# Optimization experiments

Hardware: AMD Instinct MI355X
Metric: run time of the kernel (lower is better)

The kernel has to match this reference:

```python
"""Hybrid streaming-encoder residual block (Hymba-style parallel head groups).

Per layer (post-LN with DeepNorm residual scaling):
  proj = h @ w_in  -> columns split into [S5 channels | diff-attn q | k | v]
  mixer A: S5 diagonal complex state-space layer (groups of 16 channels -> 64-dim complex state), GELU + GLU
  mixer B: differential attention (two softmax maps, difference weights the values) with T5 relative bias
           and a block-causal chunk mask (chunks of CHUNK frames)
  h = LayerNorm(alpha*h + concat(A, B) @ w_out)
  h = LayerNorm(alpha*h + ConvGatedMLP(h))   (causal depthwise conv width 3 on the gate branch)
Input x: (BATCH, SEQ, D_MODEL) float32.  Output: (BATCH, SEQ, D_MODEL).
"""
import math
import jax, jax.numpy as jnp
from jax import lax

D_MODEL = 4096
BATCH = 1
SEQ = 8192
DEPTH = 1

CHUNK = 64
MIX_WIDTH = D_MODEL
SSM_WIDTH = MIX_WIDTH // 2
SSM_GROUP = 16
SSM_GROUPS = SSM_WIDTH // SSM_GROUP
SSM_STATE = 64
ATT_QK_DIM = 128
ATT_V_DIM = 2 * ATT_QK_DIM
ATT_WIDTH = MIX_WIDTH - SSM_WIDTH
ATT_HEADS = ATT_WIDTH // ATT_V_DIM
QK_WIDTH = ATT_HEADS * 2 * ATT_QK_DIM
IN_WIDTH = SSM_WIDTH + 2 * QK_WIDTH + ATT_WIDTH
D_FF = ((8 * D_MODEL // 3 + 255) // 256) * 256
CONV_WIDTH = 3
REL_BUCKETS = 32
REL_MAX_DIST = 128
Q_BLOCK = 128
ALPHA = (2 * DEPTH) ** 0.25
BETA = (8 * DEPTH) ** -0.25
LN_EPS = 1e-5
NEG_INF = -1e30


def layer_norm(x, g, b):
    xf = x.astype(jnp.float32)
    mu = jnp.mean(xf, axis=-1, keepdims=True)
    xc = xf - mu
    var = jnp.mean(xc * xc, axis=-1, keepdims=True)
    return (xc * lax.rsqrt(var + LN_EPS) * g.astype(jnp.float32) + b.astype(jnp.float32)).astype(x.dtype)


def ssm_mixer(u, log_step, lam_re, lam_im, b_re, b_im, c_re, c_im, d_skip, w_glu, b_glu):
    f32 = jnp.float32
    bsz, seq, _ = u.shape
    ug = u.reshape(bsz, seq, SSM_GROUPS, SSM_GROUP).astype(f32)
    step = jnp.exp(log_step.astype(f32))[:, None]
    lr = lam_re.astype(f32)
    li = lam_im.astype(f32)
    mag = jnp.exp(lr * step)
    ab_re = mag * jnp.cos(li * step)
    ab_im = mag * jnp.sin(li * step)
    den = lr * lr + li * li
    nr = ab_re - 1.0
    ni = ab_im
    z_re = (nr * lr + ni * li) / den
    z_im = (ni * lr - nr * li) / den
    br = b_re.astype(f32)
    bi = b_im.astype(f32)
    bb_re = z_re[..., None] * br - z_im[..., None] * bi
    bb_im = z_re[..., None] * bi + z_im[..., None] * br
    bu_re = jnp.einsum('bsgh,gnh->bsgn', ug, bb_re)
    bu_im = jnp.einsum('bsgh,gnh->bsgn', ug, bb_im)
    a_re = jnp.broadcast_to(ab_re, bu_re.shape)
    a_im = jnp.broadcast_to(ab_im, bu_im.shape)

    def combine(e1, e2):
        a1r, a1i, b1r, b1i = e1
        a2r, a2i, b2r, b2i = e2
        return (a2r * a1r - a2i * a1i,
                a2r * a1i + a2i * a1r,
                a2r * b1r - a2i * b1i + b2r,
                a2r * b1i + a2i * b1r + b2i)

    _, _, h_re, h_im = lax.associative_scan(combine, (a_re, a_im, bu_re, bu_im), axis=1)
    y = (jnp.einsum('ghn,bsgn->bsgh', c_re.astype(f32), h_re)
         - jnp.einsum('ghn,bsgn->bsgh', c_im.astype(f32), h_im))
    y = y + d_skip.astype(f32).reshape(SSM_GROUPS, SSM_GROUP) * ug
    y = jax.nn.gelu(y.reshape(bsz, seq, SSM_WIDTH).astype(u.dtype))
    return y * jax.nn.sigmoid(y @ w_glu + b_glu)


def t5_bucket(rel):
    half = REL_BUCKETS // 2
    max_exact = half // 2
    ret = jnp.where(rel > 0, half, 0)
    n = jnp.abs(rel)
    nf = jnp.maximum(n, 1).astype(jnp.float32)
    large = max_exact + (jnp.log(nf / max_exact) / math.log(REL_MAX_DIST / max_exact)
                         * (half - max_exact)).astype(jnp.int32)
    large = jnp.minimum(large, half - 1)
    return ret + jnp.where(n < max_exact, n, large)


def diff_attention(q, k, v, rel_bias, lam_q1, lam_k1, lam_q2, lam_k2, subln_g, lambda_init):
    f32 = jnp.float32
    bsz, seq = q.shape[0], q.shape[1]
    nb = seq // Q_BLOCK
    scale = ATT_QK_DIM ** -0.5
    lam = (jnp.exp(jnp.sum(lam_q1.astype(f32) * lam_k1.astype(f32)))
           - jnp.exp(jnp.sum(lam_q2.astype(f32) * lam_k2.astype(f32))) + lambda_init)
    kt = k.transpose(0, 2, 3, 1, 4)
    vt = v.transpose(0, 2, 1, 3)
    qb = (q * scale).reshape(bsz, nb, Q_BLOCK, ATT_HEADS, 2, ATT_QK_DIM).transpose(1, 0, 3, 4, 2, 5)
    kpos = jnp.arange(seq)

    def block(args):
        qblk, bidx = args
        qpos = bidx * Q_BLOCK + jnp.arange(Q_BLOCK)
        rel = kpos[None, :] - qpos[:, None]
        bias = rel_bias[t5_bucket(rel)].transpose(2, 0, 1).astype(f32)
        visible = (kpos[None, :] // CHUNK) <= (qpos[:, None] // CHUNK)
        s = jnp.einsum('bhcqd,bhckd->bhcqk', qblk, kt).astype(f32) + bias[None, :, None]
        s = jnp.where(visible, s, NEG_INF)
        p = jax.nn.softmax(s, axis=-1)
        attn = p[:, :, 0] - lam * p[:, :, 1]
        return jnp.einsum('bhqk,bhkd->bhqd', attn.astype(v.dtype), vt)

    o = lax.map(block, (qb, jnp.arange(nb)))
    o = o.transpose(1, 0, 3, 2, 4).reshape(bsz, seq, ATT_HEADS, ATT_V_DIM).astype(f32)
    o = o * lax.rsqrt(jnp.mean(o * o, axis=-1, keepdims=True) + LN_EPS) * subln_g.astype(f32)
    o = o * (1.0 - lambda_init)
    return o.reshape(bsz, seq, ATT_WIDTH).astype(v.dtype)


def conv_ffn(h, w_up, conv_w, conv_b, w_down):
    seq = h.shape[1]
    up = h @ w_up
    a, g = jnp.split(up, 2, axis=-1)
    gp = jnp.pad(g, ((0, 0), (CONV_WIDTH - 1, 0), (0, 0)))
    gc = conv_b
    for j in range(CONV_WIDTH):
        gc = gc + gp[:, j:j + seq] * conv_w[j]
    return (jax.nn.silu(gc) * a) @ w_down


def setup_inputs(seed: int = 0) -> dict:
    key = jax.random.key(seed)
    ks = jax.random.split(key, 32)
    f32 = jnp.float32
    L = DEPTH
    nrm = lambda k, shp, s: jax.random.normal(k, shp, f32) * s
    x = nrm(ks[0], (BATCH, SEQ, D_MODEL), 1.0)
    col_scale = jnp.concatenate([jnp.ones((SSM_WIDTH + 2 * QK_WIDTH,), f32),
                                 jnp.full((ATT_WIDTH,), BETA, f32)])
    w_in = nrm(ks[1], (L, D_MODEL, IN_WIDTH), D_MODEL ** -0.5) * col_scale
    ssm_log_step = jax.random.uniform(ks[2], (L, SSM_GROUPS), f32, math.log(1e-3), math.log(1e-1))
    ssm_lambda_re = -0.5 + nrm(ks[3], (L, SSM_GROUPS, SSM_STATE), 0.01)
    ssm_lambda_im = jnp.broadcast_to(math.pi * jnp.arange(SSM_STATE, dtype=f32), (L, SSM_GROUPS, SSM_STATE)) \
        + nrm(ks[4], (L, SSM_GROUPS, SSM_STATE), 0.01)
    ssm_b_re = nrm(ks[5], (L, SSM_GROUPS, SSM_STATE, SSM_GROUP), (2 * SSM_GROUP) ** -0.5)
    ssm_b_im = nrm(ks[6], (L, SSM_GROUPS, SSM_STATE, SSM_GROUP), (2 * SSM_GROUP) ** -0.5)
    ssm_c_re = nrm(ks[7], (L, SSM_GROUPS, SSM_GROUP, SSM_STATE), (2 * SSM_STATE) ** -0.5)
    ssm_c_im = nrm(ks[8], (L, SSM_GROUPS, SSM_GROUP, SSM_STATE), (2 * SSM_STATE) ** -0.5)
    ssm_d = nrm(ks[9], (L, SSM_WIDTH), 1.0)
    ssm_w_glu = nrm(ks[10], (L, SSM_WIDTH, SSM_WIDTH), SSM_WIDTH ** -0.5)
    ssm_b_glu = nrm(ks[11], (L, SSM_WIDTH), 0.02)
    att_lambda_q1 = nrm(ks[12], (L, ATT_QK_DIM), 0.1)
    att_lambda_k1 = nrm(ks[13], (L, ATT_QK_DIM), 0.1)
    att_lambda_q2 = nrm(ks[14], (L, ATT_QK_DIM), 0.1)
    att_lambda_k2 = nrm(ks[15], (L, ATT_QK_DIM), 0.1)
    att_subln_g = 1.0 + nrm(ks[16], (L, ATT_V_DIM), 0.02)
    rel_bias = nrm(ks[17], (REL_BUCKETS, ATT_HEADS), 0.5)
    w_out = nrm(ks[18], (L, MIX_WIDTH, D_MODEL), MIX_WIDTH ** -0.5 * BETA)
    ln1_g = 1.0 + nrm(ks[19], (L, D_MODEL), 0.02)
    ln1_b = nrm(ks[20], (L, D_MODEL), 0.02)
    ffn_w_up = nrm(ks[21], (L, D_MODEL, 2 * D_FF), D_MODEL ** -0.5)
    ffn_conv_w = nrm(ks[22], (L, CONV_WIDTH, D_FF), CONV_WIDTH ** -0.5)
    ffn_conv_b = nrm(ks[23], (L, D_FF), 0.02)
    ffn_w_down = nrm(ks[24], (L, D_FF, D_MODEL), D_FF ** -0.5 * BETA)
    ln2_g = 1.0 + nrm(ks[25], (L, D_MODEL), 0.02)
    ln2_b = nrm(ks[26], (L, D_MODEL), 0.02)
    return {'x': x, 'w_in': w_in, 'ssm_log_step': ssm_log_step, 'ssm_lambda_re': ssm_lambda_re,
            'ssm_lambda_im': ssm_lambda_im, 'ssm_b_re': ssm_b_re, 'ssm_b_im': ssm_b_im,
            'ssm_c_re': ssm_c_re, 'ssm_c_im': ssm_c_im, 'ssm_d': ssm_d, 'ssm_w_glu': ssm_w_glu,
            'ssm_b_glu': ssm_b_glu, 'att_lambda_q1': att_lambda_q1, 'att_lambda_k1': att_lambda_k1,
            'att_lambda_q2': att_lambda_q2, 'att_lambda_k2': att_lambda_k2, 'att_subln_g': att_subln_g,
            'rel_bias': rel_bias, 'w_out': w_out, 'ln1_g': ln1_g, 'ln1_b': ln1_b,
            'ffn_w_up': ffn_w_up, 'ffn_conv_w': ffn_conv_w, 'ffn_conv_b': ffn_conv_b,
            'ffn_w_down': ffn_w_down, 'ln2_g': ln2_g, 'ln2_b': ln2_b}


def reference(x, w_in, ssm_log_step, ssm_lambda_re, ssm_lambda_im, ssm_b_re, ssm_b_im,
              ssm_c_re, ssm_c_im, ssm_d, ssm_w_glu, ssm_b_glu, att_lambda_q1, att_lambda_k1,
              att_lambda_q2, att_lambda_k2, att_subln_g, rel_bias, w_out, ln1_g, ln1_b,
              ffn_w_up, ffn_conv_w, ffn_conv_b, ffn_w_down, ln2_g, ln2_b):
    h = x
    bsz, seq = x.shape[0], x.shape[1]
    for l in range(DEPTH):
        lambda_init = 0.8 - 0.6 * math.exp(-0.3 * l)
        proj = h @ w_in[l]
        u, q, k, v = jnp.split(proj, [SSM_WIDTH, SSM_WIDTH + QK_WIDTH, SSM_WIDTH + 2 * QK_WIDTH], axis=-1)
        q = q.reshape(bsz, seq, ATT_HEADS, 2, ATT_QK_DIM)
        k = k.reshape(bsz, seq, ATT_HEADS, 2, ATT_QK_DIM)
        v = v.reshape(bsz, seq, ATT_HEADS, ATT_V_DIM)
        y_ssm = ssm_mixer(u, ssm_log_step[l], ssm_lambda_re[l], ssm_lambda_im[l], ssm_b_re[l],
                          ssm_b_im[l], ssm_c_re[l], ssm_c_im[l], ssm_d[l], ssm_w_glu[l], ssm_b_glu[l])
        y_att = diff_attention(q, k, v, rel_bias, att_lambda_q1[l], att_lambda_k1[l],
                               att_lambda_q2[l], att_lambda_k2[l], att_subln_g[l], lambda_init)
        mix = jnp.concatenate([y_ssm, y_att], axis=-1) @ w_out[l]
        h = layer_norm(ALPHA * h + mix, ln1_g[l], ln1_b[l])
        ff = conv_ffn(h, ffn_w_up[l], ffn_conv_w[l], ffn_conv_b[l], ffn_w_down[l])
        h = layer_norm(ALPHA * h + ff, ln2_g[l], ln2_b[l])
    return h
```

## Files before the change

### kernel.hip

```cpp
#include <hip/hip_runtime.h>
#include <hip/hip_cooperative_groups.h>
#include <cstdio>
namespace cg = cooperative_groups;
#include <hip/hip_runtime.h>
namespace pg8 {
#define PG8_LAS __attribute__((address_space(3)))
typedef unsigned short bf16_t;
typedef short bf16x8 __attribute__((ext_vector_type(8)));
typedef float f32x4 __attribute__((ext_vector_type(4)));
typedef unsigned u32x4 __attribute__((ext_vector_type(4)));
constexpr int BM = 256, BK = 64, HALF = 128, HTB = HALF * BK * 2  , STAGE_BYTES = 8 * HTB, NXCD = 8, WGM = 4;

__host__ __device__ __forceinline__ int lds_byte(int r, int c) { const int st = (r >> 4) * 2 + (c >> 5), rr = r & 15, cc = c & 31, ob = rr * 64 + cc * 2; return st * 1024 + (ob ^ (((ob >> 9) & 1) << 5)); }
__host__ __device__ __forceinline__ void stage_rc(int b, int& R, int& C) { const int st = b / 1024, sb = b % 1024, swz = sb ^ (((sb >> 9) & 1) << 5); R = (st >> 1) * 16 + swz / 64; C = (st & 1) * 32 + (swz % 64) / 2; }
__host__ __device__ __forceinline__ int perm32(int rho) { const int n = rho >> 4, i = rho & 15; return 8 * (i >> 2) + 4 * n + (i & 3); }

struct Unit { int pm, pn; };
struct Gemm { const bf16_t* A; const bf16_t* Bt; int M, N, K; };

struct StaticOrder {
    int nM, nN, nwg, G, c;
    __host__ __device__ void init(int M, int N, int G_, int c_) { nM = M / BM; nN = N / BM; nwg = nM * nN; G = G_; c = c_; }
    __host__ __device__ bool next(int i, Unit& u) const {
        const long L = (long)i * G + c; if (L >= nwg) return false;
        int wgid = (int)L; { const int q = nwg / NXCD, r = nwg % NXCD, xcd = wgid % NXCD, off = wgid / NXCD; wgid = (xcd < r ? xcd * (q + 1) : r * (q + 1) + (xcd - r) * q) + off; }
        const int nig = WGM * nN, gid = wgid / nig, fm = gid * WGM, gsz = (nM - fm) < WGM ? (nM - fm) : WGM;
        u.pm = fm + ((wgid % nig) % gsz); u.pn = (wgid % nig) / gsz; return true;
    }
    __device__ __forceinline__ void a_ready(const Unit&) const {}
    __device__ __forceinline__ void done(const Unit&) const {}
};
__device__ __forceinline__ unsigned cvt_pk_bf16(float lo, float hi) { unsigned r; asm volatile("v_cvt_pk_bf16_f32 %0, %1, %2" : "=v"(r) : "v"(lo), "v"(hi)); return r; }
template <class Epi, class Sched, bool ALIGN_EPI = false, bool SP2 = false>
__device__ __forceinline__ void gemm_phase(PG8_LAS unsigned char* lds, const Gemm g, const Sched& S, const Epi& E) {
    const int tid = threadIdx.x, wid = __builtin_amdgcn_readfirstlane(tid >> 6), lane = tid & 63, wr = wid >> 2, wc = wid & 3, fr = lane & 15, fq = lane >> 4;
    const int K = g.K, nt = K / BK;
    unsigned voffA[2], voffB[2];
#pragma unroll
    for (int i = 0; i < 2; ++i) { int R, C; stage_rc(tid * 16 + i * 8192, R, C); const int Rb = Epi::PERM ? ((R & ~31) + perm32(R & 31)) : R;
        voffA[i] = (unsigned)(R * K + C) * 2u; voffB[i] = (unsigned)(Rb * K + C) * 2u; }
    const size_t kstep = (size_t)(BK * 2);
    const size_t hstep = (size_t)HALF * K * 2;
    const size_t tstep = 2 * hstep;
    const unsigned ldsw = (unsigned)wid * 1024u;
    const int aoff = lds_byte(wr * 64 + fr, fq * 8), boff = lds_byte(wc * 32 + fr, fq * 8);
#define PG8_SA(b, h) (((b) * 2 + (h)) * HTB)
#define PG8_SB(b, h) ((4 + (b) * 2 + (h)) * HTB)
#define PG8_STAGE(bufoff, gbase, voff) do { _Pragma("unroll") for (int _i = 0; _i < 2; ++_i) \
        __builtin_amdgcn_global_load_lds((const unsigned*)((const char*)(gbase) + (voff)[_i]), (PG8_LAS unsigned*)(lds + (bufoff) + ldsw + _i * 8192), 16, 0, 0); } while (0)
#define PG8_LDA(dst, b, h) do { _Pragma("unroll") for (int m = 0; m < 4; ++m) _Pragma("unroll") for (int k = 0; k < 2; ++k) dst[m][k] = *(const PG8_LAS bf16x8*)(lds + PG8_SA(b, h) + aoff + m * 2048 + k * 1024); } while (0)
#define PG8_LDB(dst, b, h) do { _Pragma("unroll") for (int n = 0; n < 2; ++n) _Pragma("unroll") for (int k = 0; k < 2; ++k) dst[n][k] = *(const PG8_LAS bf16x8*)(lds + PG8_SB(b, h) + boff + n * 2048 + k * 1024); } while (0)
#define PG8_MMA(ai, bj, At, Bt) do { __builtin_amdgcn_s_setprio(1); _Pragma("unroll") for (int m = 0; m < 4; ++m) _Pragma("unroll") for (int n = 0; n < 2; ++n) _Pragma("unroll") for (int k = 0; k < 2; ++k) \
        acc[ai][bj][m][n] = __builtin_amdgcn_mfma_f32_16x16x32_bf16(Bt[n][k], At[m][k], acc[ai][bj][m][n], 0, 0, 0); __builtin_amdgcn_s_setprio(0); } while (0)
#define PG8_WAIT_V(n) asm volatile("s_waitcnt vmcnt(" #n ")" ::: "memory")
#define PG8_WAIT_L(n) asm volatile("s_waitcnt lgkmcnt(" #n ")" ::: "memory")
#define PG8_BAR __builtin_amdgcn_s_barrier()
#define PG8_SCHED __builtin_amdgcn_sched_barrier(0)
    Unit cur, nxt; int ui = 0;
    if (!S.next(0, cur)) return;
    f32x4 acc[2][2][4][2];
#pragma unroll
    for (int a = 0; a < 2; ++a)
#pragma unroll
        for (int b = 0; b < 2; ++b)
#pragma unroll
            for (int m = 0; m < 4; ++m)
#pragma unroll
                for (int n = 0; n < 2; ++n) acc[a][b][m][n] = (f32x4){0.f, 0.f, 0.f, 0.f};
    bf16x8 At[4][2], B0[2][2], B1[2][2];
    const char* cA = (const char*)g.A + (size_t)cur.pm * tstep; const char* cB = (const char*)g.Bt + (size_t)cur.pn * tstep;
    S.a_ready(cur);
    if constexpr (SP2) {
        PG8_STAGE(PG8_SB(0, 0), cB, voffB); PG8_STAGE(PG8_SB(0, 1), cB + hstep, voffB); PG8_STAGE(PG8_SA(0, 0), cA, voffA); PG8_STAGE(PG8_SA(0, 1), cA + hstep, voffA);
        if (wr == 1) PG8_BAR;
        PG8_WAIT_V(2); PG8_BAR;
        PG8_STAGE(PG8_SB(1, 0), cB + kstep, voffB); PG8_STAGE(PG8_SA(1, 0), cA + kstep, voffA); PG8_STAGE(PG8_SB(1, 1), cB + hstep + kstep, voffB);
        PG8_WAIT_V(6); PG8_BAR;
    } else {
        PG8_STAGE(PG8_SB(0, 0), cB, voffB); PG8_STAGE(PG8_SA(0, 0), cA, voffA); PG8_STAGE(PG8_SB(0, 1), cB + hstep, voffB); PG8_STAGE(PG8_SA(0, 1), cA + hstep, voffA);
        if (wr == 1) PG8_BAR;
        PG8_WAIT_V(4); PG8_BAR;
        PG8_STAGE(PG8_SB(1, 0), cB + kstep, voffB); PG8_STAGE(PG8_SA(1, 0), cA + kstep, voffA); PG8_STAGE(PG8_SB(1, 1), cB + hstep + kstep, voffB);
        PG8_WAIT_V(6); PG8_BAR;
    }
    for (;;) {
        const bool has_next = S.next(ui + 1, nxt);
        const char* nA = has_next ? (const char*)g.A + (size_t)nxt.pm * tstep : cA; const char* nB = has_next ? (const char*)g.Bt + (size_t)nxt.pn * tstep : cB;
        for (int t = 0; t < nt; t += 2) {
            const bool last = (t == nt - 2);
            const char* a1 = cA + (size_t)(t + 1) * kstep;
            const char* a2 = last ? nA : cA + (size_t)(t + 2) * kstep; const char* b2 = last ? nB : cB + (size_t)(t + 2) * kstep;
            const char* a3 = a2 + kstep; const char* b3 = b2 + kstep;
            if (last && has_next) S.a_ready(nxt);
            if constexpr (SP2) {
            PG8_LDB(B0, 0, 0); PG8_LDB(B1, 0, 1); PG8_SCHED; PG8_LDA(At, 0, 0); PG8_STAGE(PG8_SA(1, 1), a1 + hstep, voffA);
            PG8_WAIT_V(8); PG8_WAIT_L(0); PG8_BAR; PG8_MMA(0, 0, At, B0); PG8_MMA(0, 1, At, B1); PG8_BAR; PG8_SCHED;
            PG8_LDA(At, 0, 1); PG8_STAGE(PG8_SB(0, 0), b2, voffB); PG8_STAGE(PG8_SB(0, 1), b2 + hstep, voffB); PG8_STAGE(PG8_SA(0, 0), a2, voffA);
            PG8_WAIT_V(8); PG8_WAIT_L(0); PG8_BAR; PG8_MMA(1, 0, At, B0); PG8_MMA(1, 1, At, B1); PG8_BAR; PG8_SCHED;
            PG8_LDB(B0, 1, 0); PG8_LDB(B1, 1, 1); PG8_SCHED; PG8_LDA(At, 1, 0); PG8_STAGE(PG8_SA(0, 1), a2 + hstep, voffA);
            PG8_WAIT_V(8); PG8_WAIT_L(0); PG8_BAR; PG8_MMA(0, 0, At, B0); PG8_MMA(0, 1, At, B1); PG8_BAR; PG8_SCHED;
            PG8_LDA(At, 1, 1); PG8_STAGE(PG8_SB(1, 0), b3, voffB); PG8_STAGE(PG8_SB(1, 1), b3 + hstep, voffB); PG8_STAGE(PG8_SA(1, 0), a3, voffA);
            PG8_WAIT_V(8); PG8_WAIT_L(0); PG8_BAR; PG8_MMA(1, 0, At, B0); PG8_MMA(1, 1, At, B1); PG8_BAR; PG8_SCHED;
            } else {
            PG8_LDB(B0, 0, 0); PG8_SCHED; PG8_LDA(At, 0, 0); PG8_STAGE(PG8_SA(1, 1), a1 + hstep, voffA);
            PG8_WAIT_L(8); PG8_BAR; PG8_WAIT_L(0); PG8_MMA(0, 0, At, B0); PG8_BAR; PG8_SCHED;
            PG8_LDB(B1, 0, 1); PG8_STAGE(PG8_SB(0, 0), b2, voffB);
            PG8_BAR; PG8_WAIT_L(0); PG8_MMA(0, 1, At, B1); PG8_BAR;
            PG8_LDA(At, 0, 1); PG8_STAGE(PG8_SA(0, 0), a2, voffA);
            PG8_BAR; PG8_WAIT_L(0); PG8_MMA(1, 0, At, B0); PG8_BAR; PG8_SCHED;
            PG8_STAGE(PG8_SB(0, 1), b2 + hstep, voffB);
            PG8_WAIT_V(6); PG8_BAR; PG8_MMA(1, 1, At, B1); PG8_BAR;
            PG8_LDB(B0, 1, 0); PG8_SCHED; PG8_LDA(At, 1, 0); PG8_STAGE(PG8_SA(0, 1), a2 + hstep, voffA);
            PG8_WAIT_L(8); PG8_BAR; PG8_WAIT_L(0); PG8_MMA(0, 0, At, B0); PG8_BAR; PG8_SCHED;
            PG8_LDB(B1, 1, 1); PG8_STAGE(PG8_SB(1, 0), b3, voffB);
            PG8_BAR; PG8_WAIT_L(0); PG8_MMA(0, 1, At, B1); PG8_BAR;
            PG8_LDA(At, 1, 1); PG8_STAGE(PG8_SA(1, 0), a3, voffA);
            PG8_BAR; PG8_WAIT_L(0); PG8_MMA(1, 0, At, B0); PG8_BAR; PG8_SCHED;
            PG8_STAGE(PG8_SB(1, 1), b3 + hstep, voffB);
            PG8_WAIT_V(6); PG8_BAR; PG8_MMA(1, 1, At, B1); PG8_BAR;
            }
        }
        if constexpr (ALIGN_EPI) { if (wr == 0) PG8_BAR; }
        if constexpr (!Epi::AFTER_DRAIN) { E(acc, cur, wr, wc, fr, fq); S.done(cur); }
        if (!has_next) break;
#pragma unroll
        for (int a = 0; a < 2; ++a)
#pragma unroll
            for (int b = 0; b < 2; ++b)
#pragma unroll
                for (int m = 0; m < 4; ++m)
#pragma unroll
                    for (int n = 0; n < 2; ++n) acc[a][b][m][n] = (f32x4){0.f, 0.f, 0.f, 0.f};
        cur = nxt; cA = nA; cB = nB; ++ui;
        if constexpr (ALIGN_EPI) { if (wr == 1) PG8_BAR; }
    }
    PG8_WAIT_V(0);
    if constexpr (!ALIGN_EPI) { if (wr == 0) PG8_BAR; }
    PG8_BAR;
    if constexpr (Epi::AFTER_DRAIN) { E.fused(acc, cur, wr, wc, fr, fq, lds, wid, lane); S.done(cur); }
#undef PG8_SA
#undef PG8_SB
#undef PG8_STAGE
#undef PG8_LDA
#undef PG8_LDB
#undef PG8_MMA
#undef PG8_WAIT_V
#undef PG8_WAIT_L
#undef PG8_BAR
#undef PG8_SCHED
}
}


namespace mk {
using pg8::bf16_t; using pg8::bf16x8; using pg8::f32x4; using pg8::u32x4; using pg8::cvt_pk_bf16; using pg8::Unit;
typedef float f32x16 __attribute__((ext_vector_type(16)));
typedef unsigned u32x2 __attribute__((ext_vector_type(2)));
#define LAS __attribute__((address_space(3)))
#define LDS_WAIT() asm volatile("s_waitcnt lgkmcnt(0)" ::: "memory")

constexpr int S = 8192, D = 4096, NG = 128, DFF = 11008, UPW = 22016, PW = 6144;
constexpr int NC = 16, LC = 512;
constexpr float ALPHA = 1.189207115002721f;
constexpr float LN_EPS = 1e-5f;
constexpr float LAMBDA_INIT = 0.2f;
constexpr float LOG2E = 1.4426950408889634f;
constexpr int LDS_BYTES = 147456, LDS_XB = LDS_BYTES - 16;
constexpr size_t CTL_BAR = 4096;

constexpr size_t MiB = 1ull << 20;
constexpr size_t WS_CTL = 0, WS_XB = 1 * MiB, WS_WIN = 65 * MiB, WS_P = 129 * MiB, WS_VT = 225 * MiB, WS_YG = 257 * MiB, WS_MIXA = 289 * MiB,
                 WS_GH = 1 * MiB, WS_AH = 17 * MiB  , WS_WGLU = 353 * MiB, WS_WOUT = 361 * MiB, WS_WUP = 393 * MiB, WS_WDOWN = 565 * MiB,
                 WS_R1 = 651 * MiB, WS_H1B = 779 * MiB, WS_ACT = 843 * MiB, WS_SSMA = 1015 * MiB, WS_SSMAL = WS_SSMA + 65536, WS_SSMBB = WS_SSMAL + 65536,
                 WS_SSME = 1016 * MiB, WS_END = 1017 * MiB;

struct Params { const float* in[27]; float* out; unsigned char* ws; int ph_lo, ph_hi; };

__device__ __forceinline__ float wave_sum(float v) {
#pragma unroll
    for (int o = 1; o < 64; o <<= 1) v += __shfl_xor(v, o);
    return v;
}
__device__ __forceinline__ float bf_lo(unsigned w) { return __uint_as_float(w << 16); }
__device__ __forceinline__ float bf_hi(unsigned w) { return __uint_as_float(w & 0xffff0000u); }
__device__ __forceinline__ float gelu_tanh(float y) {
    const float inner = y * (1.0f + 0.044715f * y * y);
    const float e = __builtin_amdgcn_exp2f(inner * (-2.0f * 0.7978845608028654f * LOG2E));
    return y * __builtin_amdgcn_rcpf(1.0f + e);
}
__device__ __forceinline__ float sigmoidf_(float z) { return __builtin_amdgcn_rcpf(1.0f + __builtin_amdgcn_exp2f(-z * LOG2E)); }

template <int MODE> __device__ __forceinline__ int rowmap(int n) {
    if (MODE == 0) return n;
    const int isg = n >= DFF ? 1 : 0; const int c = isg ? n - DFF : n; return 256 * (c >> 7) + 128 * isg + (c & 127);
}
template <int MODE, bool NTST> __device__ __forceinline__ void transpose_tile(const float* __restrict__ W, int K, int N, bf16_t* __restrict__ WT, LAS float* scr, int item, int lane) {
    const int nblk = N / 64;
    const int kb = item / nblk, nb = item % nblk, k0 = kb * 64, n0 = nb * 64;
#pragma unroll 8
    for (int i = 0; i < 64; ++i) scr[i * 65 + lane] = __builtin_nontemporal_load(W + (size_t)(k0 + i) * N + n0 + lane);
    LDS_WAIT();
    const int c = lane & 7;
#pragma unroll
    for (int j = 0; j < 8; ++j) {
        const int n = (lane >> 3) + 8 * j; const LAS float* s = scr + (8 * c) * 65 + n;
        u32x4 o; o.x = cvt_pk_bf16(s[0], s[65]); o.y = cvt_pk_bf16(s[130], s[195]); o.z = cvt_pk_bf16(s[260], s[325]); o.w = cvt_pk_bf16(s[390], s[455]);
        if (NTST) __builtin_nontemporal_store(o, (u32x4*)(WT + (size_t)rowmap<MODE>(n0 + n) * K + k0 + 8 * c));
        else *(u32x4*)(WT + (size_t)rowmap<MODE>(n0 + n) * K + k0 + 8 * c) = o;
    }
    LDS_WAIT();
}

__device__ __forceinline__ void phase0(const Params& p, LAS unsigned char* lds) {
    const int tid = threadIdx.x, lane = tid & 63, wid = tid >> 6;
    const int gw = blockIdx.x * 8 + wid, nw = gridDim.x * 8;
    const int gt = blockIdx.x * 512 + tid, ngt = gridDim.x * 512;
    unsigned char* ws = p.ws;
    {
        const f32x4* x4 = (const f32x4*)p.in[0]; u32x4* xb = (u32x4*)(ws + WS_XB);
        const int n8 = S * D / 8;
        for (int i = gt; i < n8; i += ngt) {
            const f32x4 a = __builtin_nontemporal_load(x4 + 2 * i), b = __builtin_nontemporal_load(x4 + 2 * i + 1);
            u32x4 w; w.x = cvt_pk_bf16(a[0], a[1]); w.y = cvt_pk_bf16(a[2], a[3]); w.z = cvt_pk_bf16(b[0], b[1]); w.w = cvt_pk_bf16(b[2], b[3]);
            xb[i] = w;
        }
    }
    for (int i = gt; i < NG * 64; i += ngt) {
        const int g = i >> 6, n = i & 63;
        const double step = exp((double)p.in[2][g]);
        const double lr = (double)p.in[3][i], li = (double)p.in[4][i];
        const double mag = exp(lr * step); double sn, cs; sincos(li * step, &sn, &cs);
        const double are = mag * cs, aim = mag * sn;
        const double den = lr * lr + li * li, nr = are - 1.0, ni = aim;
        const double zre = (nr * lr + ni * li) / den, zim = (ni * lr - nr * li) / den;
        float* A = (float*)(ws + WS_SSMA); float* AL = (float*)(ws + WS_SSMAL); bf16_t* BB = (bf16_t*)(ws + WS_SSMBB);
        const float are_f = (float)are, aim_f = (float)aim;
        A[2 * i] = are_f; A[2 * i + 1] = aim_f;
        double pr = (double)are_f, pi = (double)aim_f;
#pragma unroll
        for (int s = 0; s < 9; ++s) { const double t = pr * pr - pi * pi; pi = 2.0 * pr * pi; pr = t; }
        AL[2 * i] = (float)pr; AL[2 * i + 1] = (float)pi;
        const float* bre = p.in[5] + (size_t)i * 16; const float* bim = p.in[6] + (size_t)i * 16;
        unsigned wre[8], wim[8];
#pragma unroll
        for (int h = 0; h < 16; h += 2) {
            const double br0 = bre[h], bi0 = bim[h], br1 = bre[h + 1], bi1 = bim[h + 1];
            wre[h >> 1] = cvt_pk_bf16((float)(zre * br0 - zim * bi0), (float)(zre * br1 - zim * bi1));
            wim[h >> 1] = cvt_pk_bf16((float)(zre * bi0 + zim * br0), (float)(zre * bi1 + zim * br1));
        }
        u32x4* dre = (u32x4*)(BB + ((size_t)g * 128 + n) * 16); u32x4* dim = (u32x4*)(BB + ((size_t)g * 128 + 64 + n) * 16);
        dre[0] = (u32x4){wre[0], wre[1], wre[2], wre[3]}; dre[1] = (u32x4){wre[4], wre[5], wre[6], wre[7]};
        dim[0] = (u32x4){wim[0], wim[1], wim[2], wim[3]}; dim[1] = (u32x4){wim[4], wim[5], wim[6], wim[7]};
    }
    if (blockIdx.x == 0) { unsigned* bw = (unsigned*)(ws + WS_CTL + CTL_BAR); for (int i = tid; i < 3456; i += 512) bw[i] = 0u; }
    if (blockIdx.x == 0 && wid == 0) {
        float s1 = p.in[12][lane] * p.in[13][lane] + p.in[12][lane + 64] * p.in[13][lane + 64];
        float s2 = p.in[14][lane] * p.in[15][lane] + p.in[14][lane + 64] * p.in[15][lane + 64];
        s1 = wave_sum(s1); s2 = wave_sum(s2);
        if (lane == 0) ((float*)(ws + WS_CTL))[0] = expf(s1) - expf(s2) + LAMBDA_INIT;
    }
    LAS float* scr = (LAS float*)(lds + wid * (64 * 65 * 4));
    constexpr int T_IN = (D / 64) * (8192 / 64), T_GLU = 32 * 32, T_OUT = 64 * 64, T_UP = (D / 64) * (UPW / 64), T_DN = (DFF / 64) * (D / 64);
    constexpr int E_IN = T_IN, E_GLU = E_IN + T_GLU, E_OUT = E_GLU + T_OUT, E_UP = E_OUT + T_UP, E_DN = E_UP + T_DN;
    for (int it = gw; it < E_DN; it += nw) {
        if (it < E_IN) transpose_tile<0, false>(p.in[1], D, 8192, (bf16_t*)(ws + WS_WIN), scr, it, lane);
        else if (it < E_GLU) transpose_tile<0, true>(p.in[10], 2048, 2048, (bf16_t*)(ws + WS_WGLU), scr, it - E_IN, lane);
        else if (it < E_OUT) transpose_tile<0, true>(p.in[18], D, D, (bf16_t*)(ws + WS_WOUT), scr, it - E_GLU, lane);
        else if (it < E_UP) transpose_tile<1, true>(p.in[21], D, UPW, (bf16_t*)(ws + WS_WUP), scr, it - E_OUT, lane);
        else transpose_tile<0, true>(p.in[24], DFF, D, (bf16_t*)(ws + WS_WDOWN), scr, it - E_UP, lane);
    }
}

template <bool SWAP16> struct EpiBf16PlainT {
    static constexpr bool PERM = true, AFTER_DRAIN = false;
    bf16_t* O; int ldc;
    __device__ __forceinline__ void operator()(const f32x4 (&acc)[2][2][4][2], const Unit& u, int wr, int wc, int fr, int fq) const {
        const int row0 = u.pm * 256 + wr * 64 + fr, col0 = u.pn * 256 + wc * 32 + 8 * fq;
#pragma unroll
        for (int ai = 0; ai < 2; ++ai)
#pragma unroll
            for (int m = 0; m < 4; ++m) { bf16_t* rowp = O + (size_t)(row0 + ai * 128 + m * 16) * ldc + col0;
#pragma unroll
                for (int bj = 0; bj < 2; ++bj) { const f32x4 v0 = acc[ai][bj][m][0], v1 = acc[ai][bj][m][1];
                    u32x4 w; w.x = cvt_pk_bf16(v0[0], v0[1]); w.y = cvt_pk_bf16(v0[2], v0[3]); w.z = cvt_pk_bf16(v1[0], v1[1]); w.w = cvt_pk_bf16(v1[2], v1[3]);
                    if (SWAP16 && (m & 1)) w = (u32x4){w.z, w.w, w.x, w.y};
                    *(u32x4*)(rowp + bj * 128) = w; } }
    }
};
typedef EpiBf16PlainT<false> EpiBf16Plain;
struct EpiGlu {
    static constexpr bool PERM = true, AFTER_DRAIN = false;
    bf16_t* O; int ldo; const bf16_t* YG; const float* bias;
    __device__ __forceinline__ void operator()(const f32x4 (&acc)[2][2][4][2], const Unit& u, int wr, int wc, int fr, int fq) const {
        const int row0 = u.pm * 256 + wr * 64 + fr, col0 = u.pn * 256 + wc * 32 + 8 * fq;
#pragma unroll
        for (int bj = 0; bj < 2; ++bj) {
            const f32x4 b0 = *(const f32x4*)(bias + col0 + bj * 128), b1 = *(const f32x4*)(bias + col0 + bj * 128 + 4);
#pragma unroll
            for (int ai = 0; ai < 2; ++ai)
#pragma unroll
                for (int m = 0; m < 4; ++m) { const size_t row = (size_t)(row0 + ai * 128 + m * 16);
                    const u32x4 y = *(const u32x4*)(YG + row * 2048 + col0 + bj * 128);
                    const f32x4 z0 = acc[ai][bj][m][0] + b0, z1 = acc[ai][bj][m][1] + b1;
                    u32x4 w;
                    w.x = cvt_pk_bf16(bf_lo(y.x) * sigmoidf_(z0[0]), bf_hi(y.x) * sigmoidf_(z0[1]));
                    w.y = cvt_pk_bf16(bf_lo(y.y) * sigmoidf_(z0[2]), bf_hi(y.y) * sigmoidf_(z0[3]));
                    w.z = cvt_pk_bf16(bf_lo(y.z) * sigmoidf_(z1[0]), bf_hi(y.z) * sigmoidf_(z1[1]));
                    w.w = cvt_pk_bf16(bf_lo(y.w) * sigmoidf_(z1[2]), bf_hi(y.w) * sigmoidf_(z1[3]));
                    *(u32x4*)(O + row * ldo + col0 + bj * 128) = w; } }
    }
};
struct EpiResX {
    static constexpr bool PERM = false, AFTER_DRAIN = false;
    bf16_t* CB; const bf16_t* baseB; int ld;
    __device__ __forceinline__ void operator()(const f32x4 (&acc)[2][2][4][2], const Unit& u, int wr, int wc, int fr, int fq) const {
        const int row0 = u.pm * 256 + wr * 64 + fr, col0 = u.pn * 256 + wc * 32 + 4 * fq;
#pragma unroll
        for (int ai = 0; ai < 2; ++ai)
#pragma unroll
            for (int m = 0; m < 4; ++m) { const size_t off = (size_t)(row0 + ai * 128 + m * 16) * ld + col0;
#pragma unroll
                for (int bj = 0; bj < 2; ++bj)
#pragma unroll
                    for (int n = 0; n < 2; ++n) { const u32x2 hb = *(const u32x2*)(baseB + off + bj * 128 + n * 16);
                        const f32x4 b = {bf_lo(hb.x), bf_hi(hb.x), bf_lo(hb.y), bf_hi(hb.y)};
                        const f32x4 r = b * ALPHA + acc[ai][bj][m][n];
                        u32x2 w; w.x = cvt_pk_bf16(r[0], r[1]); w.y = cvt_pk_bf16(r[2], r[3]); *(u32x2*)(CB + off + bj * 128 + n * 16) = w; } }
    }
};
struct EpiResB {
    static constexpr bool PERM = false, AFTER_DRAIN = false;
    bf16_t* CB; const bf16_t* baseB; int ld;
    __device__ __forceinline__ void operator()(const f32x4 (&acc)[2][2][4][2], const Unit& u, int wr, int wc, int fr, int fq) const {
        const int row0 = u.pm * 256 + wr * 64 + fr, col0 = u.pn * 256 + wc * 32 + 4 * fq;
#pragma unroll
        for (int ai = 0; ai < 2; ++ai)
#pragma unroll
            for (int m = 0; m < 4; ++m) { const size_t off = (size_t)(row0 + ai * 128 + m * 16) * ld + col0;
#pragma unroll
                for (int bj = 0; bj < 2; ++bj)
#pragma unroll
                    for (int n = 0; n < 2; ++n) { const u32x2 hb = *(const u32x2*)(baseB + off + bj * 128 + n * 16);
                        const f32x4 b = {bf_lo(hb.x), bf_hi(hb.x), bf_lo(hb.y), bf_hi(hb.y)};
                        const f32x4 r = b * ALPHA + acc[ai][bj][m][n];
                        u32x2 w; w.x = cvt_pk_bf16(r[0], r[1]); w.y = cvt_pk_bf16(r[2], r[3]); *(u32x2*)(CB + off + bj * 128 + n * 16) = w; } }
    }
};
struct EpiConvGate {
    static constexpr bool PERM = true, AFTER_DRAIN = false;
    bf16_t* ACT; bf16_t* GH; bf16_t* AH; const float* cw; const float* cb;
    __device__ __forceinline__ void operator()(f32x4 (&acc)[2][2][4][2], const Unit& u, int wr, int wc, int fr, int fq) const {
        const int ch0 = u.pn * 128 + wc * 32 + 8 * fq;
#pragma unroll
        for (int ai = 0; ai < 2; ++ai) {
            const int strip = 4 * u.pm + 2 * ai + wr;
            if (fr >= 14) { const f32x4 v0 = acc[ai][1][3][0], v1 = acc[ai][1][3][1];
                u32x4 w; w.x = cvt_pk_bf16(v0[0], v0[1]); w.y = cvt_pk_bf16(v0[2], v0[3]); w.z = cvt_pk_bf16(v1[0], v1[1]); w.w = cvt_pk_bf16(v1[2], v1[3]);
                *(u32x4*)(GH + (size_t)(strip * 4 + (fr - 14)) * DFF + ch0) = w; }
            if (fr < 2) { const f32x4 v0 = acc[ai][1][0][0], v1 = acc[ai][1][0][1], a0 = acc[ai][0][0][0], a1 = acc[ai][0][0][1];
                u32x4 w; w.x = cvt_pk_bf16(v0[0], v0[1]); w.y = cvt_pk_bf16(v0[2], v0[3]); w.z = cvt_pk_bf16(v1[0], v1[1]); w.w = cvt_pk_bf16(v1[2], v1[3]);
                *(u32x4*)(GH + (size_t)(strip * 4 + 2 + fr) * DFF + ch0) = w;
                w.x = cvt_pk_bf16(a0[0], a0[1]); w.y = cvt_pk_bf16(a0[2], a0[3]); w.z = cvt_pk_bf16(a1[0], a1[1]); w.w = cvt_pk_bf16(a1[2], a1[3]);
                *(u32x4*)(AH + (size_t)(strip * 2 + fr) * DFF + ch0) = w; }
        }
#define DPPF(x, ctrl) __builtin_bit_cast(float, __builtin_amdgcn_update_dpp(0, __builtin_bit_cast(int, (x)), (ctrl), 0xf, 0xf, true))
#pragma unroll
        for (int n = 0; n < 2; ++n) {
            const f32x4 w0v = *(const f32x4*)(cw + ch0 + 4 * n), w1v = *(const f32x4*)(cw + DFF + ch0 + 4 * n), w2v = *(const f32x4*)(cw + 2 * DFF + ch0 + 4 * n), bv = *(const f32x4*)(cb + ch0 + 4 * n);
#pragma unroll
            for (int e = 0; e < 4; ++e) {
                const float w0 = w0v[e], w1 = w1v[e], w2 = w2v[e], bb = bv[e];
#pragma unroll
                for (int ai = 0; ai < 2; ++ai) {
#pragma unroll
                    for (int m = 0; m < 4; ++m) {
                        const float g = acc[ai][1][m][n][e];
                        float g1 = DPPF(g, 0x111), g2 = DPPF(g, 0x112);
                        if (m > 0) { const float gp = acc[ai][1][m - 1][n][e]; g1 += DPPF(gp, 0x10F); g2 += DPPF(gp, 0x10E); }
                        const float gc = bb + w0 * g2 + w1 * g1 + w2 * g;
                        acc[ai][0][m][n][e] = gc * sigmoidf_(gc) * acc[ai][0][m][n][e];
                    }
                }
            }
        }
#undef DPPF
        const int row0 = u.pm * 256 + wr * 64 + fr;
#pragma unroll
        for (int ai = 0; ai < 2; ++ai)
#pragma unroll
            for (int m = 0; m < 4; ++m) { const f32x4 v0 = acc[ai][0][m][0], v1 = acc[ai][0][m][1];
                u32x4 w; w.x = cvt_pk_bf16(v0[0], v0[1]); w.y = cvt_pk_bf16(v0[2], v0[3]); w.z = cvt_pk_bf16(v1[0], v1[1]); w.w = cvt_pk_bf16(v1[2], v1[3]);
                *(u32x4*)(ACT + (size_t)(row0 + ai * 128 + m * 16) * DFF + ch0) = w; }
    }
};

template <bool OUTF> __device__ __forceinline__ void ln_rows(bf16_t* RB, float* OF, const float* gam, const float* bet) {
    const int lane = threadIdx.x & 63, gw = blockIdx.x * 8 + (threadIdx.x >> 6), nw = gridDim.x * 8;
    for (int row = gw; row < S; row += nw) {
        u32x2* r2 = (u32x2*)(RB + (size_t)row * D) + lane;
        f32x4 v[16]; float s = 0.f;
#pragma unroll
        for (int j = 0; j < 16; ++j) { const u32x2 w = r2[64 * j]; v[j] = (f32x4){bf_lo(w.x), bf_hi(w.x), bf_lo(w.y), bf_hi(w.y)}; s += (v[j][0] + v[j][1]) + (v[j][2] + v[j][3]); }
        const float mean = wave_sum(s) * (1.0f / D); float q = 0.f;
#pragma unroll
        for (int j = 0; j < 16; ++j) { v[j] = v[j] - mean; q += (v[j][0] * v[j][0] + v[j][1] * v[j][1]) + (v[j][2] * v[j][2] + v[j][3] * v[j][3]); }
        const float rstd = 1.0f / sqrtf(wave_sum(q) * (1.0f / D) + LN_EPS);
#pragma unroll
        for (int j = 0; j < 16; ++j) {
            const f32x4 g = ((const f32x4*)gam)[64 * j + lane], b = ((const f32x4*)bet)[64 * j + lane];
            const f32x4 o = v[j] * rstd * g + b;
            if (OUTF) __builtin_nontemporal_store(o, (f32x4*)(OF + (size_t)row * D) + 64 * j + lane);
            else { u32x2 w; w.x = cvt_pk_bf16(o[0], o[1]); w.y = cvt_pk_bf16(o[2], o[3]); r2[64 * j] = w; }
        }
    }
}

template <int PASS> __device__ __forceinline__ void ssm_pass(const Params& p, LAS unsigned char* lds) {
    const int tid = threadIdx.x, lane = tid & 63, wid = tid >> 6, l15 = lane & 15, q4 = lane >> 4;
    const int gw = blockIdx.x * 8 + wid, nw = gridDim.x * 8;
    unsigned char* ws = p.ws;
    const bf16_t* P = (const bf16_t*)(ws + WS_P);
    const float* A = (const float*)(ws + WS_SSMA); const float* AL = (const float*)(ws + WS_SSMAL); const bf16_t* BB = (const bf16_t*)(ws + WS_SSMBB);
// ... 232 lines not shown
}
__device__ __forceinline__ void attn_phase(const Params& p, LAS unsigned char* lds) {
    for (int pr = blockIdx.x; pr < 256; pr += gridDim.x) {
        const int head = pr & 7, i = pr >> 3;
        attn_item(p, lds, head, 63 - i);
        attn_item(p, lds, head, i);
    }
}

__device__ __forceinline__ void unpack8(const u32x4 v, float (&f)[8]) { f[0] = bf_lo(v.x); f[1] = bf_hi(v.x); f[2] = bf_lo(v.y); f[3] = bf_hi(v.y); f[4] = bf_lo(v.z); f[5] = bf_hi(v.z); f[6] = bf_lo(v.w); f[7] = bf_hi(v.w); }
__device__ __forceinline__ void conv_fix(const Params& p) {
    const bf16_t* GH = (const bf16_t*)(p.ws + WS_GH); const bf16_t* AH = (const bf16_t*)(p.ws + WS_AH); bf16_t* ACT = (bf16_t*)(p.ws + WS_ACT);
    const float* cw = p.in[22]; const float* cb = p.in[23];
    const int gt = blockIdx.x * 512 + threadIdx.x, ngt = gridDim.x * 512;
    constexpr int NV = DFF / 8, NSTRIP = S / 64;
    for (int it = gt; it < NV * NSTRIP; it += ngt) {
        const int cv = it % NV, st = it / NV, ch = cv * 8;
        float gm2[8], gm1[8], g0[8], g1[8], a0[8], a1[8];
#pragma unroll
        for (int e = 0; e < 8; ++e) { gm2[e] = 0.f; gm1[e] = 0.f; }
        if (st > 0) { unpack8(*(const u32x4*)(GH + (size_t)((st - 1) * 4 + 0) * DFF + ch), gm2); unpack8(*(const u32x4*)(GH + (size_t)((st - 1) * 4 + 1) * DFF + ch), gm1); }
        unpack8(*(const u32x4*)(GH + (size_t)(st * 4 + 2) * DFF + ch), g0); unpack8(*(const u32x4*)(GH + (size_t)(st * 4 + 3) * DFF + ch), g1);
        unpack8(*(const u32x4*)(AH + (size_t)(st * 2 + 0) * DFF + ch), a0); unpack8(*(const u32x4*)(AH + (size_t)(st * 2 + 1) * DFF + ch), a1);
        float r0[8], r1[8];
#pragma unroll
        for (int e = 0; e < 8; ++e) {
            const float w0 = cw[ch + e], w1 = cw[DFF + ch + e], w2 = cw[2 * DFF + ch + e], bb = cb[ch + e];
            const float c0 = bb + w0 * gm2[e] + w1 * gm1[e] + w2 * g0[e], c1 = bb + w0 * gm1[e] + w1 * g0[e] + w2 * g1[e];
            r0[e] = c0 * sigmoidf_(c0) * a0[e]; r1[e] = c1 * sigmoidf_(c1) * a1[e];
        }
        u32x4 w; w.x = cvt_pk_bf16(r0[0], r0[1]); w.y = cvt_pk_bf16(r0[2], r0[3]); w.z = cvt_pk_bf16(r0[4], r0[5]); w.w = cvt_pk_bf16(r0[6], r0[7]);
        *(u32x4*)(ACT + (size_t)(st * 64) * DFF + ch) = w;
        w.x = cvt_pk_bf16(r1[0], r1[1]); w.y = cvt_pk_bf16(r1[2], r1[3]); w.z = cvt_pk_bf16(r1[4], r1[5]); w.w = cvt_pk_bf16(r1[6], r1[7]);
        *(u32x4*)(ACT + (size_t)(st * 64 + 1) * DFF + ch) = w;
    }
}

#define XB_TMO      128
#define XB_XCNT(j)  (256  + 64 * (j))
#define XB_XSUB(j)  (1280 + 64 * (j))
#define XB_XGEN(j)  (2304 + 64 * (j))
#define XB_TOP      3328
#define XB_TOPGEN   3392
#define XCD_BAR_WORDS 3456
#define XB_SPIN_CAP (1u << 18)

__device__ __forceinline__ unsigned xb_ld(unsigned* p)              { return __hip_atomic_load(p, __ATOMIC_RELAXED, __HIP_MEMORY_SCOPE_AGENT); }
__device__ __forceinline__ unsigned xb_add(unsigned* p, unsigned v) { return __hip_atomic_fetch_add(p, v, __ATOMIC_RELAXED, __HIP_MEMORY_SCOPE_AGENT); }
__device__ __forceinline__ unsigned xb_xcc_id() { return (unsigned)__builtin_amdgcn_s_getreg((3 << 11) | 20) & 0xFu; }
#define XB_SPIN(cond, bar) do { unsigned _sp = 0; while (cond) { __builtin_amdgcn_s_sleep(1); \
    if ((++_sp & 255u) == 0u) { if (xb_ld(&(bar)[XB_TMO])) break; if (_sp > XB_SPIN_CAP) { atomicAdd(&(bar)[XB_TMO], 1u); break; } } } } while (0)

struct XcdBarrier {
    unsigned* bar; unsigned x;
    volatile LAS unsigned* st;
};

__device__ __forceinline__ XcdBarrier xcd_barrier_post(unsigned* bar, volatile LAS unsigned* st) {
    XcdBarrier b; b.bar = bar; b.x = xb_xcc_id(); b.st = st;
    if (threadIdx.x == 0) (void)xb_add(&bar[XB_XCNT(b.x)], 1u);
    return b;
}
__device__ __forceinline__ void xcd_barrier_complete(unsigned* bar, unsigned x, unsigned& nloc, unsigned& nx) {
    const unsigned G = gridDim.x * gridDim.y * gridDim.z;
    unsigned sum, cnt, mine, sp = 0u;
    for (;;) {
        sum = 0u; cnt = 0u; mine = 0u;
#pragma unroll
        for (unsigned j = 0; j < 16; ++j) { const unsigned c = xb_ld(&bar[XB_XCNT(j)]); sum += c; cnt += (c > 0u) ? 1u : 0u; mine = (j == x) ? c : mine; }
        if (sum == G) break;
        __builtin_amdgcn_s_sleep(1);
        if ((++sp & 255u) == 0u) { if (xb_ld(&bar[XB_TMO])) break; if (sp > XB_SPIN_CAP) { atomicAdd(&bar[XB_TMO], 1u); break; } }
    }
    nloc = mine > 0u ? mine : 1u; nx = cnt > 0u ? cnt : 1u;
}

__device__ __forceinline__ void xcd_barrier(const XcdBarrier& b) {
    asm volatile("s_waitcnt vmcnt(0)" ::: "memory");
    __syncthreads();
    if (threadIdx.x == 0) {
        unsigned* bar = b.bar;
        __builtin_amdgcn_s_waitcnt(0);
        unsigned nloc = b.st[0], nx = b.st[1];
        if (nloc == 0u) { xcd_barrier_complete(bar, b.x, nloc, nx); b.st[0] = nloc; b.st[1] = nx; }
        const unsigned old = xb_add(&bar[XB_XSUB(b.x)], 1u);
        const unsigned gen = old / nloc;
        if (old + 1u == (gen + 1u) * nloc) {
            __builtin_amdgcn_fence(__ATOMIC_RELEASE, "agent");
            asm volatile("s_waitcnt vmcnt(0)" ::: "memory");
            const unsigned og = xb_add(&bar[XB_TOP], 1u);
            const unsigned tg = og / nx;
            if (og + 1u == (tg + 1u) * nx) xb_add(&bar[XB_TOPGEN], 1u);
            else XB_SPIN(xb_ld(&bar[XB_TOPGEN]) == tg, bar);
            __builtin_amdgcn_fence(__ATOMIC_ACQUIRE, "agent");
            xb_add(&bar[XB_XGEN(b.x)], 1u);
            asm volatile("s_waitcnt vmcnt(0)" ::: "memory");
        } else {
            XB_SPIN(xb_ld(&bar[XB_XGEN(b.x)]) == gen, bar);
            __builtin_amdgcn_fence(__ATOMIC_ACQUIRE, "agent");
            asm volatile("s_waitcnt vmcnt(0)" ::: "memory");
        }
    }
    __syncthreads();
}

#ifndef GEMM_SP2
#define GEMM_SP2 true
#endif
#ifndef GEMM_ALIGN_EPI
#define GEMM_ALIGN_EPI true
#endif
template <class Epi> __device__ __forceinline__ void run_gemm(LAS unsigned char* lds, const bf16_t* A, const bf16_t* Bt, int M, int N, int K, const Epi& E) {
    pg8::Gemm g{A, Bt, M, N, K}; pg8::StaticOrder So; So.init(M, N, (int)gridDim.x, (int)blockIdx.x);
    pg8::gemm_phase<Epi, pg8::StaticOrder, GEMM_ALIGN_EPI, GEMM_SP2>(lds, g, So, E);
}

__global__ void __launch_bounds__(512, 2) mega(Params p) {
    extern __shared__ __attribute__((aligned(16))) unsigned char shm[];
    LAS unsigned char* lds = (LAS unsigned char*)shm;
    cg::grid_group grid = cg::this_grid();
    unsigned char* ws = p.ws;
#ifndef PHMASK
#define PHMASK 0x7ff
#endif
#define IN(k) ((((PHMASK) >> (k)) & 1) && p.ph_lo <= (k) && (k) < p.ph_hi)
#define SEAM(k) do { if (IN(k) && IN((k) + 1)) xcd_barrier(xbar); } while (0)
    if (threadIdx.x < 4) ((volatile LAS unsigned*)(lds + LDS_XB))[threadIdx.x] = 0u;
    __syncthreads();
    if (IN(0)) phase0(p, lds);
    if (IN(0) && IN(1)) grid.sync();
    XcdBarrier xbar = xcd_barrier_post((unsigned*)(ws + WS_CTL + CTL_BAR), (volatile LAS unsigned*)(lds + LDS_XB));
    if (IN(1)) {
        run_gemm(lds, (const bf16_t*)(ws + WS_XB), (const bf16_t*)(ws + WS_WIN), S, PW, D, EpiBf16Plain{(bf16_t*)(ws + WS_P), PW});
        run_gemm(lds, (const bf16_t*)(ws + WS_WIN) + (size_t)PW * D, (const bf16_t*)(ws + WS_XB), 2048, S, D, EpiBf16PlainT<true>{(bf16_t*)(ws + WS_VT), S});
    }
    SEAM(1);
    if (IN(2)) ssm_pass<1>(p, lds);
    SEAM(2);
    if (IN(3)) {
#ifndef NO_ATT
        attn_phase(p, lds);
#endif
#ifndef NO_SSM2
        ssm_pass<2>(p, lds);
#endif
        __syncthreads(); }
    SEAM(3);
    if (IN(4)) run_gemm(lds, (const bf16_t*)(ws + WS_YG), (const bf16_t*)(ws + WS_WGLU), S, 2048, 2048, EpiGlu{(bf16_t*)(ws + WS_MIXA), D, (const bf16_t*)(ws + WS_YG), p.in[11]});
    SEAM(4);
    if (IN(5)) run_gemm(lds, (const bf16_t*)(ws + WS_MIXA), (const bf16_t*)(ws + WS_WOUT), S, D, D, EpiResX{(bf16_t*)(ws + WS_H1B), (const bf16_t*)(ws + WS_XB), D});
    SEAM(5);
    if (IN(6)) ln_rows<false>((bf16_t*)(ws + WS_H1B), nullptr, p.in[19], p.in[20]);
    SEAM(6);
    if (IN(7)) run_gemm(lds, (const bf16_t*)(ws + WS_H1B), (const bf16_t*)(ws + WS_WUP), S, UPW, D, EpiConvGate{(bf16_t*)(ws + WS_ACT), (bf16_t*)(ws + WS_GH), (bf16_t*)(ws + WS_AH), p.in[22], p.in[23]});
    SEAM(7);
    if (IN(8)) conv_fix(p);
    SEAM(8);
    if (IN(9)) run_gemm(lds, (const bf16_t*)(ws + WS_ACT), (const bf16_t*)(ws + WS_WDOWN), S, D, DFF, EpiResB{(bf16_t*)(ws + WS_R1), (const bf16_t*)(ws + WS_H1B), D});
    SEAM(9);
    if (IN(10)) ln_rows<true>((bf16_t*)(ws + WS_R1), p.out, p.in[25], p.in[26]);
#undef IN
#undef SEAM
}
}

extern "C" void kernel_launch(void* const* d_in, const int* in_sizes, int n_in, void* d_out, int out_size, void* d_ws, size_t ws_size, hipStream_t stream) {
    static int grid = 0;
    if (grid == 0) {
        if (n_in != 27 || ws_size < mk::WS_END) { fprintf(stderr, "kernel_launch: unexpected inputs (n_in %d, ws %zu)\n", n_in, ws_size); grid = -1; return; }
        int dev = 0, cus = 0, per_cu = 0;
        (void)hipGetDevice(&dev); (void)hipDeviceGetAttribute(&cus, hipDeviceAttributeMultiprocessorCount, dev);
        if (hipFuncSetAttribute((const void*)mk::mega, hipFuncAttributeMaxDynamicSharedMemorySize, mk::LDS_BYTES) != hipSuccess) { fprintf(stderr, "kernel_launch: hipFuncSetAttribute failed\n"); grid = -1; return; }
        if (hipOccupancyMaxActiveBlocksPerMultiprocessor(&per_cu, (const void*)mk::mega, 512, mk::LDS_BYTES) != hipSuccess || per_cu < 1) { fprintf(stderr, "kernel_launch: occupancy query says %d\n", per_cu); per_cu = 1; }
        (void)hipGetLastError();
        grid = cus * 1;
        if (grid <= 0) grid = 256;
    }
    if (grid < 0) return;
    mk::Params p{};
    for (int i = 0; i < 27; ++i) p.in[i] = (const float*)d_in[i];
    p.out = (float*)d_out; p.ws = (unsigned char*)d_ws; p.ph_lo = 0; p.ph_hi = 11;
    void* args[] = {&p};
    const hipError_t e = hipLaunchCooperativeKernel((const void*)mk::mega, dim3(grid), dim3(512), args, mk::LDS_BYTES, stream);
    if (e != hipSuccess) fprintf(stderr, "kernel_launch: cooperative launch failed: %s (grid %d)\n", hipGetErrorString(e), grid);
}
```

Baseline: 3.317 ms.

## Defer down-projection weight transpose into idle blocks of up-GEMM phase

Moves the fp32-to-bf16 transpose of the FFN down-projection weight out of phase 0. It now runs in phase 7 on the blocks that sit idle in the up-projection GEMM's final tail wave, shortening phase 0 and filling load imbalance. It adds a wider-load transpose variant that uses 16-byte global loads, and raises the GEMM tile group width WGM from 4 to 8 to change L2 reuse. The gain depends on how many blocks are idle in the tail and whether the extra memory traffic competes with the GEMM.

```diff
diff --git a/kernel.hip b/kernel.hip
--- a/kernel.hip
+++ b/kernel.hip
@@ -9,7 +9,7 @@
 typedef short bf16x8 __attribute__((ext_vector_type(8)));
 typedef float f32x4 __attribute__((ext_vector_type(4)));
 typedef unsigned u32x4 __attribute__((ext_vector_type(4)));
-constexpr int BM = 256, BK = 64, HALF = 128, HTB = HALF * BK * 2  , STAGE_BYTES = 8 * HTB, NXCD = 8, WGM = 4;
+constexpr int BM = 256, BK = 64, HALF = 128, HTB = HALF * BK * 2  , STAGE_BYTES = 8 * HTB, NXCD = 8, WGM = 8;
 
 __host__ __device__ __forceinline__ int lds_byte(int r, int c) { const int st = (r >> 4) * 2 + (c >> 5), rr = r & 15, cc = c & 31, ob = rr * 64 + cc * 2; return st * 1024 + (ob ^ (((ob >> 9) & 1) << 5)); }
 __host__ __device__ __forceinline__ void stage_rc(int b, int& R, int& C) { const int st = b / 1024, sb = b % 1024, swz = sb ^ (((sb >> 9) & 1) << 5); R = (st >> 1) * 16 + swz / 64; C = (st & 1) * 32 + (swz % 64) / 2; }
@@ -211,6 +211,26 @@
     LDS_WAIT();
 }
 
+template <int MODE, bool NTST> __device__ __forceinline__ void transpose_tile_wide(const float* __restrict__ W, int K, int N, bf16_t* __restrict__ WT, LAS float* scr, int item, int lane) {
+    const int nblk = N / 64;
+    const int kb = item / nblk, nb = item % nblk, k0 = kb * 64, n0 = nb * 64;
+    f32x4 v[16];
+#pragma unroll
+    for (int i = 0; i < 16; ++i) v[i] = __builtin_nontemporal_load((const f32x4*)(W + (size_t)(k0 + 4 * i + (lane >> 4)) * N + n0 + 4 * (lane & 15)));
+#pragma unroll
+    for (int i = 0; i < 16; ++i) { LAS float* d = scr + (4 * i + (lane >> 4)) * 65 + 4 * (lane & 15); d[0] = v[i][0]; d[1] = v[i][1]; d[2] = v[i][2]; d[3] = v[i][3]; }
+    LDS_WAIT();
+    const int c = lane & 7;
+#pragma unroll
+    for (int j = 0; j < 8; ++j) {
+        const int n = (lane >> 3) + 8 * j; const LAS float* s = scr + (8 * c) * 65 + n;
+        u32x4 o; o.x = cvt_pk_bf16(s[0], s[65]); o.y = cvt_pk_bf16(s[130], s[195]); o.z = cvt_pk_bf16(s[260], s[325]); o.w = cvt_pk_bf16(s[390], s[455]);
+        if (NTST) __builtin_nontemporal_store(o, (u32x4*)(WT + (size_t)rowmap<MODE>(n0 + n) * K + k0 + 8 * c));
+        else *(u32x4*)(WT + (size_t)rowmap<MODE>(n0 + n) * K + k0 + 8 * c) = o;
+    }
+    LDS_WAIT();
+}
+
 __device__ __forceinline__ void phase0(const Params& p, LAS unsigned char* lds) {
     const int tid = threadIdx.x, lane = tid & 63, wid = tid >> 6;
     const int gw = blockIdx.x * 8 + wid, nw = gridDim.x * 8;
@@ -262,12 +282,11 @@
     LAS float* scr = (LAS float*)(lds + wid * (64 * 65 * 4));
     constexpr int T_IN = (D / 64) * (8192 / 64), T_GLU = 32 * 32, T_OUT = 64 * 64, T_UP = (D / 64) * (UPW / 64), T_DN = (DFF / 64) * (D / 64);
     constexpr int E_IN = T_IN, E_GLU = E_IN + T_GLU, E_OUT = E_GLU + T_OUT, E_UP = E_OUT + T_UP, E_DN = E_UP + T_DN;
-    for (int it = gw; it < E_DN; it += nw) {
+    for (int it = gw; it < E_UP; it += nw) {
         if (it < E_IN) transpose_tile<0, false>(p.in[1], D, 8192, (bf16_t*)(ws + WS_WIN), scr, it, lane);
         else if (it < E_GLU) transpose_tile<0, true>(p.in[10], 2048, 2048, (bf16_t*)(ws + WS_WGLU), scr, it - E_IN, lane);
         else if (it < E_OUT) transpose_tile<0, true>(p.in[18], D, D, (bf16_t*)(ws + WS_WOUT), scr, it - E_GLU, lane);
-        else if (it < E_UP) transpose_tile<1, true>(p.in[21], D, UPW, (bf16_t*)(ws + WS_WUP), scr, it - E_OUT, lane);
-        else transpose_tile<0, true>(p.in[24], DFF, D, (bf16_t*)(ws + WS_WDOWN), scr, it - E_UP, lane);
+        else transpose_tile<1, true>(p.in[21], D, UPW, (bf16_t*)(ws + WS_WUP), scr, it - E_OUT, lane);
     }
 }
 
@@ -806,7 +825,19 @@
     SEAM(5);
     if (IN(6)) ln_rows<false>((bf16_t*)(ws + WS_H1B), nullptr, p.in[19], p.in[20]);
     SEAM(6);
-    if (IN(7)) run_gemm(lds, (const bf16_t*)(ws + WS_H1B), (const bf16_t*)(ws + WS_WUP), S, UPW, D, EpiConvGate{(bf16_t*)(ws + WS_ACT), (bf16_t*)(ws + WS_GH), (bf16_t*)(ws + WS_AH), p.in[22], p.in[23]});
+    if (IN(7)) {
+        run_gemm(lds, (const bf16_t*)(ws + WS_H1B), (const bf16_t*)(ws + WS_WUP), S, UPW, D, EpiConvGate{(bf16_t*)(ws + WS_ACT), (bf16_t*)(ws + WS_GH), (bf16_t*)(ws + WS_AH), p.in[22], p.in[23]});
+        {
+            const int nun = (S / 256) * (UPW / 256), G = (int)gridDim.x, rem = nun % G;
+            const int sp0 = rem, nsp = G - rem;
+            if ((int)blockIdx.x >= sp0) {
+                const int wid = threadIdx.x >> 6, lane = threadIdx.x & 63;
+                LAS float* scr = (LAS float*)(lds + wid * (64 * 65 * 4));
+                constexpr int T_DN = (DFF / 64) * (D / 64);
+                for (int it = ((int)blockIdx.x - sp0) * 8 + wid; it < T_DN; it += nsp * 8) transpose_tile_wide<0, true>(p.in[24], DFF, D, (bf16_t*)(ws + WS_WDOWN), scr, it, lane);
+            }
+        }
+    }
     SEAM(7);
     if (IN(8)) conv_fix(p);
     SEAM(8);
```

New measurement: 3.304 ms. Within noise of the previous version (-0.4%).
